# Performance work log

Hardware: AMD Instinct MI355X
Metric: run time of the kernel (lower is better)

## Reference

```python
import numpy as np
import jax
import jax.numpy as jnp
from jax import lax

D_MODEL = 1024
BATCH = 4
SEQ = 8192
DEPTH = 1

HEAD_DIM = 64
NSA_HEADS = 8
NSA_KV_HEADS = 2
NSA_GROUP = NSA_HEADS // NSA_KV_HEADS
MOBA_HEADS = 8
D_NSA = NSA_HEADS * HEAD_DIM
D_NSA_KV = NSA_KV_HEADS * HEAD_DIM
D_MOBA = MOBA_HEADS * HEAD_DIM
D_MIX = D_NSA + D_MOBA
N_NSA_BRANCHES = 3
ROPE_THETA = 500000.0
ROPE_DIM = HEAD_DIM // 4
CMP_BLOCK = 32
CMP_STRIDE = 16
CMP_HIDDEN = 4 * HEAD_DIM
SEL_BLOCK = 64
SEL_TOPK = 16
WINDOW = 512
NSA_Q_CHUNK = 64
MOBA_BLOCK = 256
MOBA_TOPK = 3
MOBA_Q_CHUNK = 32
LN_EPS = 1e-5
DEEPNORM_ALPHA = (2.0 * DEPTH) ** 0.25
DEEPNORM_BETA = (8.0 * DEPTH) ** -0.25
NEG_BIG = -1e30
POS_BIG = 1e30

PROJ_SIZES = (D_NSA, D_NSA_KV, D_NSA_KV, D_NSA_KV, D_NSA_KV, D_NSA_KV, D_NSA_KV,
              N_NSA_BRANCHES * NSA_HEADS, D_NSA, D_MOBA, D_MOBA, D_MOBA, D_MOBA)
VALUE_SLOTS = (2, 4, 6, 11)
D_PROJ = sum(PROJ_SIZES)
PROJ_OFFSETS = tuple(int(o) for o in np.cumsum(PROJ_SIZES)[:-1])


def rope_tables(T):
    inv_freq = ROPE_THETA ** (-jnp.arange(0, ROPE_DIM, 2, dtype=jnp.float32) / ROPE_DIM)
    ang = jnp.arange(T, dtype=jnp.float32)[:, None] * inv_freq[None, :]
    return jnp.cos(ang), jnp.sin(ang)


def partial_rope(x, cos, sin):
    half = ROPE_DIM // 2
    xr = x[..., :ROPE_DIM].astype(jnp.float32)
    x1, x2 = xr[..., :half], xr[..., half:]
    c = cos[None, :, None, :]
    s = sin[None, :, None, :]
    rot = jnp.concatenate([x1 * c - x2 * s, x2 * c + x1 * s], axis=-1).astype(x.dtype)
    return jnp.concatenate([rot, x[..., ROPE_DIM:]], axis=-1)


def masked_softmax(s, mask):
    s = jnp.where(mask, s.astype(jnp.float32), NEG_BIG)
    m = jnp.max(s, axis=-1, keepdims=True)
    e = jnp.where(mask, jnp.exp(s - m), 0.0)
    d = jnp.sum(e, axis=-1, keepdims=True)
    return e / jnp.where(d > 0, d, 1.0)


def layer_norm(h, gain, bias):
    hf = h.astype(jnp.float32)
    mu = jnp.mean(hf, axis=-1, keepdims=True)
    var = jnp.mean(jnp.square(hf - mu), axis=-1, keepdims=True)
    y = (hf - mu) * lax.rsqrt(var + LN_EPS) * gain.astype(jnp.float32) + bias.astype(jnp.float32)
    return y.astype(h.dtype)


def gather_blocks(blocks, idx):
    return jax.vmap(jax.vmap(lambda bl, ix: bl[ix]))(blocks, idx)


def compress(kv, pos, w1, b1, w2):
    B, T, G, d = kv.shape
    n_per = CMP_BLOCK // CMP_STRIDE
    nc0 = T // CMP_STRIDE
    nc = nc0 - n_per + 1
    ch = kv.reshape(B, nc0, CMP_STRIDE, G, d)
    blocks = jnp.concatenate([ch[:, i:i + nc] for i in range(n_per)], axis=2)
    blocks = blocks + pos[None, None, :, None, :]
    flat = blocks.transpose(0, 3, 1, 2, 4).reshape(B, G, nc, CMP_BLOCK * d)
    return jax.nn.silu(flat @ w1 + b1) @ w2


def nsa_attention(q, k_cmp, v_cmp, k_slc, v_slc, k_win, v_win, gate_logits,
                  cmp_pos_k, cmp_w1_k, cmp_b1_k, cmp_w2_k,
                  cmp_pos_v, cmp_w1_v, cmp_b1_v, cmp_w2_v, cos, sin):
    B, T = q.shape[0], q.shape[1]
    G, R, d = NSA_KV_HEADS, NSA_GROUP, HEAD_DIM
    scale = d ** -0.5

    def to_groups(a):
        return a.reshape(B, T, G, R, d).transpose(0, 2, 3, 1, 4)

    q_raw = to_groups(q)
    q_rot = to_groups(partial_rope(q, cos, sin))

    kc = compress(k_cmp, cmp_pos_k, cmp_w1_k, cmp_b1_k, cmp_w2_k)
    vc = compress(v_cmp, cmp_pos_v, cmp_w1_v, cmp_b1_v, cmp_w2_v)
    nc = kc.shape[2]
    ns = T // SEL_BLOCK
    ks = partial_rope(k_slc, cos, sin).transpose(0, 2, 1, 3).reshape(B, G, ns, SEL_BLOCK, d)
    vs = v_slc.transpose(0, 2, 1, 3).reshape(B, G, ns, SEL_BLOCK, d)
    pad = ((0, 0), (0, 0), (WINDOW, 0), (0, 0))
    kw = jnp.pad(partial_rope(k_win, cos, sin).transpose(0, 2, 1, 3), pad)
    vw = jnp.pad(v_win.transpose(0, 2, 1, 3), pad)
    gates = jax.nn.sigmoid(gate_logits.astype(jnp.float32)).reshape(B, T, G, R, N_NSA_BRANCHES)
    gates = gates.transpose(0, 2, 3, 1, 4)

    c_start = jnp.arange(nc)[:, None] * CMP_STRIDE
    s_start = jnp.arange(ns)[None, :] * SEL_BLOCK
    overlap = ((c_start < s_start + SEL_BLOCK) & (c_start + CMP_BLOCK > s_start)).astype(jnp.float32)
    cmp_end = jnp.arange(nc) * CMP_STRIDE + CMP_BLOCK - 1
    n_sel = min(SEL_TOPK, ns)
    Qc = NSA_Q_CHUNK
    blk_ids = jnp.arange(ns)

    def chunk(c):
        s0 = c * Qc
        t = s0 + jnp.arange(Qc)
        qr = lax.dynamic_slice_in_dim(q_rot, s0, Qc, axis=3)
        qn = lax.dynamic_slice_in_dim(q_raw, s0, Qc, axis=3)
        g = lax.dynamic_slice_in_dim(gates, s0, Qc, axis=3)

        sc = jnp.einsum('bghqd,bgcd->bghqc', qn, kc) * scale
        pc = masked_softmax(sc, cmp_end[None, :] <= t[:, None])
        o_cmp = jnp.einsum('bghqc,bgcd->bghqd', pc.astype(vc.dtype), vc)

        imp = jnp.einsum('bghqc,cs->bgqs', pc, overlap)
        qblk = (t // SEL_BLOCK)[:, None]
        forced = (blk_ids[None, :] == 0) | (blk_ids[None, :] == qblk) | (blk_ids[None, :] == qblk - 1)
        imp = jnp.where(forced, POS_BIG, jnp.where(blk_ids[None, :] > qblk, NEG_BIG, imp))
        _, idx = lax.top_k(imp, n_sel)
        gk = gather_blocks(ks, idx)
        gv = gather_blocks(vs, idx)
        kpos = idx[..., None] * SEL_BLOCK + jnp.arange(SEL_BLOCK)
        ms = (kpos <= t[None, None, :, None, None]).reshape(B, G, 1, Qc, n_sel * SEL_BLOCK)
        ss = jnp.einsum('bghqd,bgqnld->bghqnl', qr, gk) * scale
        ps = masked_softmax(ss.reshape(B, G, R, Qc, n_sel * SEL_BLOCK), ms)
        ps = ps.reshape(ss.shape).astype(gv.dtype)
        o_slc = jnp.einsum('bghqnl,bgqnld->bghqd', ps, gv)

        kwin = lax.dynamic_slice_in_dim(kw, s0, Qc + WINDOW, axis=2)
        vwin = lax.dynamic_slice_in_dim(vw, s0, Qc + WINDOW, axis=2)
        kpos_w = (s0 - WINDOW + jnp.arange(Qc + WINDOW))[None, :]
        mw = (kpos_w <= t[:, None]) & (kpos_w > t[:, None] - WINDOW) & (kpos_w >= 0)
        sw = jnp.einsum('bghqd,bgkd->bghqk', qr, kwin) * scale
        pw = masked_softmax(sw, mw).astype(vwin.dtype)
        o_win = jnp.einsum('bghqk,bgkd->bghqd', pw, vwin)

        o = g[..., 0:1] * o_cmp + g[..., 1:2] * o_slc + g[..., 2:3] * o_win
        return o.astype(q.dtype)

    out = lax.map(chunk, jnp.arange(T // Qc))
    return out.transpose(1, 0, 4, 2, 3, 5).reshape(B, T, D_NSA)


def moba_attention(q, k, v, cos, sin):
    B, T = q.shape[0], q.shape[1]
    H, d, MB = MOBA_HEADS, HEAD_DIM, MOBA_BLOCK
    scale = d ** -0.5
    nb = max(-(-T // MB), 2)
    Tp = nb * MB
    pad = ((0, 0), (0, Tp - T), (0, 0), (0, 0))
    qp = jnp.pad(partial_rope(q, cos, sin), pad).transpose(0, 2, 1, 3)
    kp = jnp.pad(partial_rope(k, cos, sin), pad).transpose(0, 2, 1, 3)
    vp = jnp.pad(v, pad).transpose(0, 2, 1, 3)
    kb = kp.reshape(B, H, nb, MB, d)
    vb = vp.reshape(B, H, nb, MB, d)
    kmean = jnp.mean(kb.astype(jnp.float32), axis=3)
    k_top = min(MOBA_TOPK, nb - 1)
    Qc = MOBA_Q_CHUNK
    blk_ids = jnp.arange(nb)

    def chunk(c):
        s0 = c * Qc
        own = s0 // MB
        t = s0 + jnp.arange(Qc)
        qc = lax.dynamic_slice_in_dim(qp, s0, Qc, axis=2)
        sg = jnp.einsum('bhqd,bhnd->bhqn', qc.astype(jnp.float32), kmean)
        sg = jnp.where(blk_ids < own, sg, NEG_BIG)
        _, idx = lax.top_k(sg, k_top)
        valid = idx < own
        gk = gather_blocks(kb, idx)
        gv = gather_blocks(vb, idx)
        sp = jnp.einsum('bhqd,bhqnld->bhqnl', qc, gk).reshape(B, H, Qc, k_top * MB)
        mp = jnp.broadcast_to(valid[..., None], (B, H, Qc, k_top, MB)).reshape(B, H, Qc, k_top * MB)
        ko = lax.dynamic_slice_in_dim(kp, own * MB, MB, axis=2)
        vo = lax.dynamic_slice_in_dim(vp, own * MB, MB, axis=2)
        so = jnp.einsum('bhqd,bhld->bhql', qc, ko)
        mo = jnp.broadcast_to((own * MB + jnp.arange(MB))[None, :] <= t[:, None], so.shape)
        s = jnp.concatenate([sp, so], axis=-1) * scale
        m = jnp.concatenate([mp, mo], axis=-1)
        p = masked_softmax(s, m).astype(v.dtype)
        pp = p[..., :k_top * MB].reshape(B, H, Qc, k_top, MB)
        o = jnp.einsum('bhqnl,bhqnld->bhqd', pp, gv) + jnp.einsum('bhql,bhld->bhqd', p[..., k_top * MB:], vo)
        return o.astype(q.dtype)

    out = lax.map(chunk, jnp.arange(Tp // Qc))
    return out.transpose(1, 0, 3, 2, 4).reshape(B, Tp, D_MOBA)[:, :T]


def hybrid_layer(x, w_in, cmp_pos_k, cmp_w1_k, cmp_b1_k, cmp_w2_k,
                 cmp_pos_v, cmp_w1_v, cmp_b1_v, cmp_w2_v, w_out, ln_gain, ln_bias, cos, sin):
    B, T, _ = x.shape
    proj = x @ w_in
    (nsa_q, nsa_kc, nsa_vc, nsa_ks, nsa_vs, nsa_kw, nsa_vw, nsa_g, nsa_z,
     moba_q, moba_k, moba_v, moba_z) = jnp.split(proj, list(PROJ_OFFSETS), axis=-1)

    def heads(a, h):
        return a.reshape(B, T, h, HEAD_DIM)

    y_nsa = nsa_attention(heads(nsa_q, NSA_HEADS),
                          heads(nsa_kc, NSA_KV_HEADS), heads(nsa_vc, NSA_KV_HEADS),
                          heads(nsa_ks, NSA_KV_HEADS), heads(nsa_vs, NSA_KV_HEADS),
                          heads(nsa_kw, NSA_KV_HEADS), heads(nsa_vw, NSA_KV_HEADS),
                          nsa_g, cmp_pos_k, cmp_w1_k, cmp_b1_k, cmp_w2_k,
                          cmp_pos_v, cmp_w1_v, cmp_b1_v, cmp_w2_v, cos, sin)
    y_moba = moba_attention(heads(moba_q, MOBA_HEADS), heads(moba_k, MOBA_HEADS),
                            heads(moba_v, MOBA_HEADS), cos, sin)
    y = jnp.concatenate([y_nsa * jax.nn.silu(nsa_z), y_moba * jax.nn.silu(moba_z)], axis=-1)
    sub = y @ w_out
    return layer_norm(DEEPNORM_ALPHA * x + sub, ln_gain, ln_bias)


def setup_inputs(seed: int = 0) -> dict:
    key = jax.random.key(seed)
    ks = jax.random.split(key, 13)
    f32 = jnp.float32
    col_scale = np.ones((D_PROJ,), np.float32)
    starts = (0,) + PROJ_OFFSETS
    for slot in VALUE_SLOTS:
# ... rest of the reference not shown
```

## Files before the change

kernel.hip:

```cpp
#include <hip/hip_runtime.h>
#include <hip/hip_cooperative_groups.h>
#include <cstdio>
#include <cstdint>
namespace cg = cooperative_groups;
#define DI __device__ __forceinline__
namespace pg8 {
#define PG8_LAS __attribute__((address_space(3)))
typedef unsigned short bf16_t;
typedef short bf16x8 __attribute__((ext_vector_type(8)));
typedef float f32x4 __attribute__((ext_vector_type(4)));
typedef unsigned u32x4 __attribute__((ext_vector_type(4)));
constexpr int BM = 256, BK = 64, HALF = 128, HTB = HALF * BK * 2  , STAGE_BYTES = 8 * HTB, NXCD = 8, WGM = 8;

__host__ __device__ __forceinline__ int lds_byte(int r, int c) { const int st = (r >> 4) * 2 + (c >> 5), rr = r & 15, cc = c & 31, ob = rr * 64 + cc * 2; return st * 1024 + (ob ^ (((ob >> 9) & 1) << 5)); }
__host__ __device__ __forceinline__ void stage_rc(int b, int& R, int& C) { const int st = b / 1024, sb = b % 1024, swz = sb ^ (((sb >> 9) & 1) << 5); R = (st >> 1) * 16 + swz / 64; C = (st & 1) * 32 + (swz % 64) / 2; }
__host__ __device__ __forceinline__ int perm32(int rho) { const int n = rho >> 4, i = rho & 15; return 8 * (i >> 2) + 4 * n + (i & 3); }

struct Unit { int pm, pn; };
struct Gemm { const bf16_t* A; const bf16_t* Bt; int M, N, K; };

struct StaticOrder {
    int nM, nN, nwg, G, c;
    __host__ __device__ void init(int M, int N, int G_, int c_) { nM = M / BM; nN = N / BM; nwg = nM * nN; G = G_; c = c_; }
    __host__ __device__ bool next(int i, Unit& u) const {
// ... 445 lines not shown
            const int nc2 = c - 2;
            const unsigned k0 = (lane >= 1 && lane <= nc2) ? __float_as_uint(v0) + 1u : 0u, k1 = (lane + 64 <= nc2) ? __float_as_uint(v1) + 1u : 0u;
            unsigned lo = 1u, hb = 0x7f800002u; unsigned long long m0 = 0ull, m1 = 0ull; bool exact = false;
            while (hb - lo > 1u) {
                const unsigned mid = lo + ((hb - lo) >> 1);
                m0 = __ballot(k0 >= mid); m1 = __ballot(k1 >= mid);
                const int cnt = __popcll(m0) + __popcll(m1);
                if (cnt == 13) { exact = true; break; }
                if (cnt > 13) lo = mid; else hb = mid;
            }
            if (!exact) {
                const unsigned long long gg0 = __ballot(k0 > lo), gg1 = __ballot(k1 > lo), e0 = __ballot(k0 == lo), e1 = __ballot(k1 == lo);
                const int need = 13 - __popcll(gg0) - __popcll(gg1);
                const unsigned long long lt = (1ull << lane) - 1ull;
                const int r0 = __popcll(e0 & lt), r1 = __popcll(e0) + __popcll(e1 & lt);
                m0 = gg0 | __ballot(k0 == lo && r0 < need); m1 = gg1 | __ballot(k1 == lo && r1 < need);
            }
            s0 = m0 | 1ull; s1 = m1;
            if (c - 1 < 64) s0 |= 1ull << (c - 1); else s1 |= 1ull << (c - 65);
            if (c < 64) s0 |= 1ull << c; else s1 |= 1ull << (c - 64);
        }
        if (lane == 0) { LAS unsigned* sp = selb + (8 * wid + q2) * 4; sp[0] = (unsigned)s0; sp[1] = (unsigned)(s0 >> 32); sp[2] = (unsigned)s1; sp[3] = (unsigned)(s1 >> 32); }
    }
    const unsigned sb0 = selb[(8 * wid + qi) * 4 + 0], sb1 = selb[(8 * wid + qi) * 4 + 1], sb2 = selb[(8 * wid + qi) * 4 + 2], sb3 = selb[(8 * wid + qi) * 4 + 3];
    load_q(qr, P.QR() + qoff, hi);
    const bf16_t* ks = P.KS() + (size_t)(b * 2 + g) * SEQ * 64; const bf16_t* vs = P.VS() + (size_t)(b * 2 + g) * SEQ * 64;
    float mneg = 0.f; bool has = false; l = 0.f; zero2(o);
    TILE_LOOP(c + 1, ks + (size_t)i * 4096, vs + (size_t)i * 4096, true,
              { klo = 0; const unsigned w = i < 32 ? sb0 : i < 64 ? sb1 : i < 96 ? sb2 : sb3; khi = (i == c) ? (tq - 64 * c) : (((w >> (i & 31)) & 1u) ? 63 : -1); },
              tile_online2(slot, qr, klo, khi, mneg, has, l, o, lane, r32, hi));
    l += xhalf(l);
    { const float f = l > 0.f ? g1 / l : 0.f;
#pragma unroll
      for (int r = 0; r < 16; ++r) { otl[r * 512] += f * o[0][r]; otl[(16 + r) * 512] += f * o[1][r]; } }
    const bf16_t* kw = P.KW() + (size_t)(b * 2 + g) * SEQ * 64; const bf16_t* vw = P.VW() + (size_t)(b * 2 + g) * SEQ * 64;
    const int j0 = c > 8 ? c - 8 : 0;
    mneg = 0.f; has = false; l = 0.f; zero2(o);
    TILE_LOOP(c - j0 + 1, kw + (size_t)(j0 + i) * 4096, vw + (size_t)(j0 + i) * 4096, true,
              { const int base = 64 * (j0 + i); klo = tq - 511 - base; khi = tq - base; },
              tile_online2(slot, qr, klo, khi, mneg, has, l, o, lane, r32, hi));
    l += xhalf(l);
    { const float f = l > 0.f ? g2 / l : 0.f;
#pragma unroll
      for (int r = 0; r < 16; ++r) { o[0][r] = otl[r * 512] + f * o[0][r]; o[1][r] = otl[(16 + r) * 512] + f * o[1][r]; } }
    write_y(o, 1.0f, P.ZS() + row * 1024 + H * 64, P.Y() + row * 1024 + H * 64, hi);
}
constexpr int LCAP = 8192;
DI void moba_select_item(const AP& P, lptr lds, int b, int h, int own, int wid, int lane, int tid) {
    const int r32 = lane & 31, hi = lane >> 5;
    const int tq = 256 * own + 32 * wid + r32, bh = b * 8 + h;
    unsigned bits = 0u;
    if (own <= 3) bits = (1u << own) - 1u;
    else {
        bf16x8 qr[4]; load_q(qr, P.MQ() + ((size_t)bh * SEQ + tq) * 64, hi);
        { const int j = tid >> 4, d4 = (tid & 15) * 4;
          const f32x4 km = *(const f32x4*)(P.KM() + ((size_t)bh * 32 + j) * 64 + d4);
          const unsigned h01 = pg8::cvtpk(km[0], km[1]), h23 = pg8::cvtpk(km[2], km[3]);
          const unsigned l01 = pg8::cvtpk(km[0] - bf_lo(h01), km[1] - bf_hi(h01)), l23 = pg8::cvtpk(km[2] - bf_lo(h23), km[3] - bf_hi(h23));
          const int off = (d4 >> 3) * 1024 + j * 16 + (d4 & 7) * 2;
          *(LAS u32x2*)(lds + off) = (u32x2){h01, h23}; *(LAS u32x2*)(lds + 16384 + off) = (u32x2){l01, l23}; }
        __syncthreads();
        f32x16 sg;
#pragma unroll
        for (int r = 0; r < 16; ++r) sg[r] = 0.f;
        { lcptr kb = lds + hi * 1024 + r32 * 16;
#pragma unroll
          for (int d0 = 0; d0 < 4; ++d0) { const bf16x8 a = *(const LAS bf16x8*)(kb + d0 * 2048), a2 = *(const LAS bf16x8*)(kb + 16384 + d0 * 2048); sg = MFMA32(a, qr[d0], sg); sg = MFMA32(a2, qr[d0], sg); } }
#pragma unroll
        for (int r = 0; r < 16; ++r) if (crow(r, hi) >= own) sg[r] = -INFINITY;
#pragma unroll
        for (int rd = 0; rd < 3; ++rd) {
            float best = sg[0]; int bj = crow(0, hi);
#pragma unroll
            for (int r = 1; r < 16; ++r) if (sg[r] > best) { best = sg[r]; bj = crow(r, hi); }
            const float ob = xhalf(best); const int oj = __shfl_xor(bj, 32);
            if (ob > best || (ob == best && oj < bj)) { best = ob; bj = oj; }
            if (best > -INFINITY) bits |= 1u << bj;
#pragma unroll
            for (int r = 0; r < 16; ++r) if (crow(r, hi) == bj) sg[r] = -INFINITY;
        }
        __syncthreads();
    }
    unsigned* cnt = P.CNT() + bh * 32; unsigned* list = P.LIST() + (size_t)bh * 32 * LCAP;
    for (int j = 0; j < own; ++j) {
        const bool sel = (hi == 0) && ((bits >> j) & 1u);
        const unsigned long long mask = __ballot(sel);
        if (mask) {
            const int first = __ffsll((long long)mask) - 1;
            unsigned base = 0u;
            if (lane == first) base = atomicAdd(cnt + j, (unsigned)__popcll(mask));
            base = __shfl(base, first);
            if (sel) list[(size_t)j * LCAP + base + __popcll(mask & ((1ull << lane) - 1ull))] = ((unsigned)tq << 2) | (unsigned)__popc(bits & ((1u << j) - 1u));
        }
    }
}
DI void moba_past_item(const AP& P, lptr lds, int bhj, int g, int wid, int lane) {
    const int r32 = lane & 31, hi = lane >> 5, bh = bhj >> 5, j = bhj & 31;
    const unsigned cnt = P.CNT()[bhj], idx = 256u * g + 32u * wid + r32;
    const bool valid = idx < cnt;
    const unsigned e = P.LIST()[(size_t)bhj * LCAP + (valid ? idx : 256u * g)];
    const int tq = (int)(e >> 2), slot = (int)(e & 3u);
    bf16x8 qr[4]; load_q(qr, P.MQ() + ((size_t)bh * SEQ + tq) * 64, hi);
    const bf16_t* mk = P.MK() + ((size_t)bh * SEQ + 256 * j) * 64; const bf16_t* mv = P.MV() + ((size_t)bh * SEQ + 256 * j) * 64;
    float mneg = 0.f, l = 0.f; bool has = false; f32x16 o[2]; zero2(o);
    TILE_LOOP(4, mk + (size_t)i * 4096, mv + (size_t)i * 4096, true, { klo = 0; khi = valid ? 63 : -1; }, tile_online2(slot, qr, klo, khi, mneg, has, l, o, lane, r32, hi));
    l += xhalf(l);
    if (valid) {
        const size_t prow = ((size_t)bh * SEQ + tq) * 3 + slot;
        bf16_t* po = P.PO() + prow * 64;
#pragma unroll
        for (int dh = 0; dh < 2; ++dh)
#pragma unroll
            for (int gq = 0; gq < 4; ++gq) { u32x2 w; w.x = pg8::cvtpk(o[dh][4 * gq], o[dh][4 * gq + 1]); w.y = pg8::cvtpk(o[dh][4 * gq + 2], o[dh][4 * gq + 3]); *(u32x2*)(po + 32 * dh + 8 * gq + 4 * hi) = w; }
        if (hi == 0) { float* pm = (float*)P.PML() + prow * 2; pm[0] = -mneg; pm[1] = l; }
    }
}
DI void moba_own_item(const AP& P, lptr lds, int b, int h, int own, int wid, int lane) {
    const int r32 = lane & 31, hi = lane >> 5;
    const int tq = 256 * own + 32 * wid + r32, bh = b * 8 + h;
    const size_t hb = (size_t)bh * SEQ * 64;
    const size_t row = (size_t)b * SEQ + tq;
    bf16x8 qr[4]; load_q(qr, P.MQ() + hb + (size_t)tq * 64, hi);
    float mneg = 0.f, l = 0.f; bool has = false; f32x16 o[2]; zero2(o);
    const int np = own < 3 ? own : 3;
    if (np > 0) {
        const size_t prow = ((size_t)bh * SEQ + tq) * 3;
        const float* pm = P.PML() + prow * 2;
        float mm[3], ll[3];
#pragma unroll
        for (int s = 0; s < 3; ++s) { mm[s] = s < np ? pm[2 * s] : -INFINITY; ll[s] = s < np ? pm[2 * s + 1] : 0.f; }
        const float mx = fmaxf(fmaxf(mm[0], mm[1]), mm[2]);
        mneg = -mx; has = true;
#pragma unroll
        for (int s = 0; s < 3; ++s) if (s < np) {
            const float w = __builtin_amdgcn_exp2f(mm[s] - mx);
            if (hi == 0) l += ll[s] * w;
            const bf16_t* po = P.PO() + (prow + s) * 64;
#pragma unroll
            for (int dh = 0; dh < 2; ++dh)
#pragma unroll
                for (int gq = 0; gq < 4; ++gq) { const u32x2 z = *(const u32x2*)(po + 32 * dh + 8 * gq + 4 * hi);
                    o[dh][4 * gq] += w * bf_lo(z.x); o[dh][4 * gq + 1] += w * bf_hi(z.x); o[dh][4 * gq + 2] += w * bf_lo(z.y); o[dh][4 * gq + 3] += w * bf_hi(z.y); }
        }
    }
    const bf16_t* mk = P.MK() + hb + (size_t)own * 256 * 64; const bf16_t* mv = P.MV() + hb + (size_t)own * 256 * 64;
    TILE_LOOP(4, mk + (size_t)i * 4096, mv + (size_t)i * 4096, true, { klo = 0; khi = 32 * wid + r32 - 64 * i; }, tile_online2(slot, qr, klo, khi, mneg, has, l, o, lane, r32, hi));
    l += xhalf(l);
    write_y(o, l > 0.f ? 1.0f / l : 0.f, P.ZS() + row * 1024 + 512 + h * 64, P.Y() + row * 1024 + 512 + h * 64, hi);
}
}
using att::lptr; using att::lcptr;
using pg8::bf16_t; using pg8::bf16x8; using pg8::u32x4; using pg8::f32x4;
constexpr int NWAVES = 8, NTHREADS = 512;
constexpr int BATCH = 4, T = 8192, DM = 1024, M = BATCH * T;
constexpr int NPROJ = 4096;
constexpr float LN_EPS = 1e-5f;
constexpr size_t MiB = 1u << 20;
constexpr size_t WS_CTL = 0;
constexpr size_t WS_ROPE = 1 * MiB;
constexpr size_t WS_B1P = WS_ROPE + 512 * 1024;
constexpr size_t WS_KM = 2 * MiB;
constexpr size_t WS_KCC = WS_KM + 256 * 1024;
constexpr size_t WS_VCC = WS_KCC + 512 * 1024;
constexpr size_t WS_W2T = WS_VCC + 512 * 1024;
constexpr size_t WS_W1T = 4 * MiB;
constexpr size_t WS_WOT = 6 * MiB;
constexpr size_t WS_WT = 8 * MiB;
constexpr size_t WS_XB = 16 * MiB;
constexpr size_t WS_Y = WS_XB;
constexpr size_t WS_QN = 80 * MiB, WS_QR = 112 * MiB;
constexpr size_t WS_KC = 144 * MiB, WS_VC = 152 * MiB, WS_KS = 160 * MiB, WS_VS = 168 * MiB, WS_KW = 176 * MiB, WS_VW = 184 * MiB;
constexpr size_t WS_ZS = 192 * MiB;
constexpr size_t WS_MQ = 256 * MiB, WS_MK = 288 * MiB, WS_MV = 320 * MiB;
constexpr size_t WS_GT = 352 * MiB;
constexpr size_t WS_LIST = 356 * MiB;
constexpr size_t WS_PO = 388 * MiB;
constexpr size_t WS_PML = 484 * MiB;
constexpr size_t WS_END = 490 * MiB;
constexpr int CW_CNT = 8192;
constexpr int LDS_BYTES = 136192;
constexpr int LDS_MISC = 135168;
constexpr int CW_BAR = 1024; static_assert(1024 + 3456 <= 8192, "barrier words below the list counters");

static_assert(WS_QN == (80ull << 20) && WS_QR == (112ull << 20) && WS_KCC == (2ull << 20) + 256 * 1024 && WS_VCC == (2ull << 20) + 768 * 1024 && WS_KS == (160ull << 20) && WS_VS == (168ull << 20) && WS_KW == (176ull << 20) && WS_VW == (184ull << 20) && WS_ZS == (192ull << 20) && WS_MQ == (256ull << 20) && WS_MK == (288ull << 20) && WS_MV == (320ull << 20) && WS_GT == (352ull << 20) && WS_KM == (2ull << 20) && WS_Y == (16ull << 20) && WS_KC == (144ull << 20) && WS_VC == (152ull << 20) && WS_ROPE == (1ull << 20) && WS_CTL + CW_CNT * 4 == 32768 && WS_LIST == (356ull << 20) && WS_PO == (388ull << 20) && WS_PML == (484ull << 20), "AP / EpiProj offsets");
struct Args { const float* in[13]; float* out; unsigned char* ws; int ph_lo, ph_hi; };

DI unsigned pk2(float lo, float hi) { return pg8::cvtpk(lo, hi); }
template <class Map> DI void transpose_item(const float* W, int ldw, Map srccol, bf16_t* WT, int K, LAS float* scr, int kb, int nb, int lane) {
    const int k0 = 64 * kb, n0 = 32 * nb; const int sc = srccol(n0 + (lane & 31));
#pragma unroll 8
    for (int i = 0; i < 32; ++i) { const int kk = 2 * i + (lane >> 5); scr[kk * 33 + (lane & 31)] = sc >= 0 ? W[(size_t)(k0 + kk) * ldw + sc] : 0.f; }
    asm volatile("s_waitcnt lgkmcnt(0)" ::: "memory");
    const int c = lane & 7;
#pragma unroll
    for (int j = 0; j < 4; ++j) { const int n = (lane >> 3) + 8 * j; const LAS float* s = scr + (8 * c) * 33 + n;
        u32x4 o; o.x = pk2(s[0 * 33], s[1 * 33]); o.y = pk2(s[2 * 33], s[3 * 33]); o.z = pk2(s[4 * 33], s[5 * 33]); o.w = pk2(s[6 * 33], s[7 * 33]);
        *(u32x4*)(WT + (size_t)(n0 + n) * K + k0 + 8 * c) = o; }
    asm volatile("s_waitcnt lgkmcnt(0)" ::: "memory");
}
struct MapIdent { DI int operator()(int n) const { return n; } };
struct MapProj { DI int operator()(int n) const { return n < 1280 ? n : n < 3840 ? n + 24 : n < 3864 ? n - 2560 : -1; } };
DI float wave_sum(float v) {
#pragma unroll
    for (int o = 1; o < 64; o <<= 1) v += __shfl_xor(v, o);
    return v;
}
DI void sincos_d(double a, double& s, double& c) {
    const double q = __builtin_rint(a * 0.63661977236758134308);
    double r = __builtin_fma(-q, 1.57079632679489655800e+00, a); r = __builtin_fma(-q, 6.12323399573676603587e-17, r);
    const double r2 = r * r;
    double ps = -1.0 / 1307674368000.0; ps = ps * r2 + 1.0 / 6227020800.0; ps = ps * r2 - 1.0 / 39916800.0; ps = ps * r2 + 1.0 / 362880.0; ps = ps * r2 - 1.0 / 5040.0; ps = ps * r2 + 1.0 / 120.0; ps = ps * r2 - 1.0 / 6.0; ps = ps * r2 * r + r;
    double pc = 1.0 / 20922789888000.0; pc = pc * r2 - 1.0 / 87178291200.0; pc = pc * r2 + 1.0 / 479001600.0; pc = pc * r2 - 1.0 / 3628800.0; pc = pc * r2 + 1.0 / 40320.0; pc = pc * r2 - 1.0 / 720.0; pc = pc * r2 + 1.0 / 24.0; pc = pc * r2 - 0.5; pc = pc * r2 + 1.0;
    const int qi = (int)((long long)q & 3);
    s = (qi == 0) ? ps : (qi == 1) ? pc : (qi == 2) ? -ps : -pc;
    c = (qi == 0) ? pc : (qi == 1) ? -ps : (qi == 2) ? -pc : ps;
}
#define XB_TMO      128
#define XB_XCNT(j)  (256  + 64 * (j))
#define XB_XSUB(j)  (1280 + 64 * (j))
#define XB_XGEN(j)  (2304 + 64 * (j))
#define XB_TOP      3328
#define XB_TOPGEN   3392
#define XCD_BAR_WORDS 3456
#define XB_SPIN_CAP (1u << 18)

__device__ __forceinline__ unsigned xb_ld(unsigned* p)              { return __hip_atomic_load(p, __ATOMIC_RELAXED, __HIP_MEMORY_SCOPE_AGENT); }
__device__ __forceinline__ unsigned xb_add(unsigned* p, unsigned v) { return __hip_atomic_fetch_add(p, v, __ATOMIC_RELAXED, __HIP_MEMORY_SCOPE_AGENT); }
__device__ __forceinline__ unsigned xb_xcc_id() { return (unsigned)__builtin_amdgcn_s_getreg((3 << 11) | 20) & 0xFu; }
#define XB_SPIN(cond, bar) do { unsigned _sp = 0; while (cond) { __builtin_amdgcn_s_sleep(1); \
    if ((++_sp & 255u) == 0u) { if (xb_ld(&(bar)[XB_TMO])) break; if (_sp > XB_SPIN_CAP) { atomicAdd(&(bar)[XB_TMO], 1u); break; } } } } while (0)

struct XcdBarrier {
    unsigned* bar; unsigned x;
    volatile LAS unsigned* st;
};

__device__ __forceinline__ XcdBarrier xcd_barrier_post(unsigned* bar, volatile LAS unsigned* st) {
    XcdBarrier b; b.bar = bar; b.x = xb_xcc_id(); b.st = st;
    if (threadIdx.x == 0) (void)xb_add(&bar[XB_XCNT(b.x)], 1u);
    return b;
}
__device__ __forceinline__ void xcd_barrier_complete(unsigned* bar, unsigned x, unsigned& nloc, unsigned& nx) {
    const unsigned G = gridDim.x * gridDim.y * gridDim.z;
    unsigned sum, cnt, mine, sp = 0u;
    for (;;) {
        sum = 0u; cnt = 0u; mine = 0u;
#pragma unroll
        for (unsigned j = 0; j < 16; ++j) { const unsigned c = xb_ld(&bar[XB_XCNT(j)]); sum += c; cnt += (c > 0u) ? 1u : 0u; mine = (j == x) ? c : mine; }
        if (sum == G) break;
        __builtin_amdgcn_s_sleep(1);
        if ((++sp & 255u) == 0u) { if (xb_ld(&bar[XB_TMO])) break; if (sp > XB_SPIN_CAP) { atomicAdd(&bar[XB_TMO], 1u); break; } }
    }
    nloc = mine > 0u ? mine : 1u; nx = cnt > 0u ? cnt : 1u;
}

__device__ __forceinline__ void xcd_barrier(const XcdBarrier& b) {
    asm volatile("s_waitcnt vmcnt(0)" ::: "memory");
    __syncthreads();
    if (threadIdx.x == 0) {
        unsigned* bar = b.bar;
        __builtin_amdgcn_s_waitcnt(0);
        unsigned nloc = b.st[0], nx = b.st[1];
        if (nloc == 0u) { xcd_barrier_complete(bar, b.x, nloc, nx); b.st[0] = nloc; b.st[1] = nx; }
        const unsigned old = xb_add(&bar[XB_XSUB(b.x)], 1u);
        const unsigned gen = old / nloc;
        if (old + 1u == (gen + 1u) * nloc) {
            __builtin_amdgcn_fence(__ATOMIC_RELEASE, "agent");
            asm volatile("s_waitcnt vmcnt(0)" ::: "memory");
            const unsigned og = xb_add(&bar[XB_TOP], 1u);
            const unsigned tg = og / nx;
            if (og + 1u == (tg + 1u) * nx) xb_add(&bar[XB_TOPGEN], 1u);
            else XB_SPIN(xb_ld(&bar[XB_TOPGEN]) == tg, bar);
            __builtin_amdgcn_fence(__ATOMIC_ACQUIRE, "agent");
            xb_add(&bar[XB_XGEN(b.x)], 1u);
            asm volatile("s_waitcnt vmcnt(0)" ::: "memory");
        } else {
            XB_SPIN(xb_ld(&bar[XB_XGEN(b.x)]) == gen, bar);
            __builtin_amdgcn_fence(__ATOMIC_ACQUIRE, "agent");
            asm volatile("s_waitcnt vmcnt(0)" ::: "memory");
        }
    }
    __syncthreads();
}

struct Frame { lptr lds; int tid, lane, wave, G, bx; };

DI void p0_prep(const Args& a, const Frame& F) {
    unsigned char* ws = a.ws;
    LAS float* scr = (LAS float*)(F.lds + F.wave * 16384);
    const int gw = F.bx * NWAVES + F.wave, NGW = F.G * NWAVES;
    if (F.bx == 0) { for (int i = F.tid; i < CW_CNT + 1024; i += NTHREADS) ((unsigned*)(ws + WS_CTL))[i] = 0u; }
    constexpr int I0 = 16 * 128, I1 = 16 * 32, I2 = 32 * 8, I3 = 4 * 2, I4 = 128;
    constexpr int NITEMS = I0 + I1 + 2 * I2 + 2 * I3 + I4;
    for (int it = gw; it < NITEMS; it += NGW) {
        int r = it;
        if (r < I0) { transpose_item(a.in[1], 3864, MapProj(), (bf16_t*)(ws + WS_WT), 1024, scr, r / 128, r % 128, F.lane); continue; } r -= I0;
        if (r < I1) { transpose_item(a.in[10], 1024, MapIdent(), (bf16_t*)(ws + WS_WOT), 1024, scr, r / 32, r % 32, F.lane); continue; } r -= I1;
        if (r < 2 * I2) { const int kv = r / I2; r %= I2; transpose_item(a.in[kv ? 7 : 3], 256, MapIdent(), (bf16_t*)(ws + WS_W1T) + (size_t)kv * 256 * 2048, 2048, scr, r / 8, r % 8, F.lane); continue; } r -= 2 * I2;
        if (r < 2 * I3) { const int kv = r / I3; r %= I3; transpose_item(a.in[kv ? 9 : 5], 64, MapIdent(), (bf16_t*)(ws + WS_W2T) + (size_t)kv * 64 * 256, 256, scr, r / 2, r % 2, F.lane); continue; } r -= 2 * I3;
        {
            float* pp = (float*)(ws + WS_B1P) + (size_t)r * 512;
#pragma unroll
            for (int e = 0; e < 8; ++e) { const int idx = e * 64 + F.lane, kv = idx >> 8, n = idx & 255; const float* pos = a.in[kv ? 6 : 2]; const float* w1 = a.in[kv ? 7 : 3];
                float s = 0.f;
#pragma unroll
                for (int k = 0; k < 16; ++k) s += pos[16 * r + k] * w1[(size_t)(16 * r + k) * 256 + n];
                pp[idx] = s; }
        }
    }
    { const f32x4* x4 = (const f32x4*)a.in[0]; u32x4* xb = (u32x4*)(ws + WS_XB); const size_t n8 = (size_t)M * DM / 8, stride = (size_t)F.G * NTHREADS;
      for (size_t i = (size_t)F.bx * NTHREADS + F.tid; i < n8; i += stride) { const f32x4 v0 = x4[2 * i], v1 = x4[2 * i + 1]; u32x4 o; o.x = pk2(v0[0], v0[1]); o.y = pk2(v0[2], v0[3]); o.z = pk2(v1[0], v1[1]); o.w = pk2(v1[2], v1[3]); xb[i] = o; } }
    { float* rp = (float*)(ws + WS_ROPE);
      for (int i = F.bx * NTHREADS + F.tid; i < T * 8; i += F.G * NTHREADS) { const int t = i >> 3, f = i & 7;
          const float invf = f == 0 ? 1.0f : f == 1 ? 0.19392274f : f == 2 ? 0.03760603f : f == 3 ? 0.0072926646f : f == 4 ? 0.0014142136f : f == 5 ? 0.0002742482f : f == 6 ? 5.318296e-05f : 1.0313386e-05f;
          const float ang = (float)t * invf; double s, c; sincos_d((double)ang, s, c);
          rp[t * 16 + f] = (float)c; rp[t * 16 + 8 + f] = (float)s; } }
}
DI void p2_compress_item(const Args& a, const Frame& F, int item) {
    unsigned char* ws = a.ws;
    const int kv = item >> 6, bg = (item >> 3) & 7, ib = item & 7;
    const bf16_t* src = (const bf16_t*)(ws + (kv ? WS_VC : WS_KC)) + (size_t)bg * T * 64;
    const bf16_t* w1t = (const bf16_t*)(ws + WS_W1T) + (size_t)kv * 256 * 2048;
    const bf16_t* w2t = (const bf16_t*)(ws + WS_W2T) + (size_t)kv * 64 * 256;
    bf16_t* dst = (bf16_t*)(ws + (kv ? WS_VCC : WS_KCC)) + (size_t)bg * 512 * 64;
    LAS float* b1p = (LAS float*)(F.lds);
    LAS float* red = (LAS float*)(F.lds + 1024);
    LAS bf16_t* Hs = (LAS bf16_t*)(F.lds + 4096);
    const int lane = F.lane, wid = F.wave, r32 = lane & 31, hi = lane >> 5;
    { const int n = F.tid & 255, half = F.tid >> 8; const float* pp = (const float*)(ws + WS_B1P) + kv * 256 + n; float s = 0.f;
      for (int j = 0; j < 64; ++j) s += pp[(size_t)(half * 64 + j) * 512];
      red[half * 256 + n] = s; }
    __syncthreads();
    if (F.tid < 256) b1p[F.tid] = red[F.tid] + red[256 + F.tid] + a.in[kv ? 8 : 4][F.tid];
    __syncthreads();
    att::f32x16 acc0, acc1;
#pragma unroll
    for (int r = 0; r < 16; ++r) { acc0[r] = 0.f; acc1[r] = 0.f; }
    { int i0 = 64 * ib + r32, i1 = i0 + 32; i0 = i0 < 510 ? i0 : 510; i1 = i1 < 510 ? i1 : 510;
      const bf16_t* a0p = src + (size_t)i0 * 16 * 64 + 8 * hi; const bf16_t* a1p = src + (size_t)i1 * 16 * 64 + 8 * hi; const bf16_t* bp = w1t + (size_t)(32 * wid + r32) * 2048 + 8 * hi;
#pragma unroll 4
      for (int s = 0; s < 128; ++s) { const bf16x8 fa0 = *(const bf16x8*)(a0p + 16 * s), fa1 = *(const bf16x8*)(a1p + 16 * s), fb = *(const bf16x8*)(bp + 16 * s);
          acc0 = MFMA32(fa0, fb, acc0); acc1 = MFMA32(fa1, fb, acc1); } }
    { const int n = 32 * wid + r32; const float bb = b1p[n];
#pragma unroll
      for (int r = 0; r < 16; ++r) { const int i = att::crow(r, hi);
          Hs[i * 264 + n] = (bf16_t)(pg8::cvtpk(pg8::silu_f(acc0[r] + bb), 0.f) & 0xffffu); Hs[(i + 32) * 264 + n] = (bf16_t)(pg8::cvtpk(pg8::silu_f(acc1[r] + bb), 0.f) & 0xffffu); } }
    __syncthreads();
    if (wid < 4) {
        const int rt = wid >> 1, ct = wid & 1; att::f32x16 acc2;
#pragma unroll
        for (int r = 0; r < 16; ++r) acc2[r] = 0.f;
#pragma unroll
        for (int s = 0; s < 16; ++s) { const bf16x8 fa = *(const LAS bf16x8*)(Hs + (32 * rt + r32) * 264 + 16 * s + 8 * hi), fb = *(const bf16x8*)(w2t + (size_t)(32 * ct + r32) * 256 + 16 * s + 8 * hi);
            acc2 = MFMA32(fa, fb, acc2); }
#pragma unroll
        for (int r = 0; r < 16; ++r) { const int i = 64 * ib + 32 * rt + att::crow(r, hi); dst[(size_t)i * 64 + 32 * ct + r32] = (bf16_t)(pg8::cvtpk(acc2[r], 0.f) & 0xffffu); }
    }
    __syncthreads();
}
DI void p2_kmean_item(const Args& a, const Frame& F, int item) {
    const bf16_t* mk = (const bf16_t*)(a.ws + WS_MK) + (size_t)item * 256 * 64;
    const int c = F.lane & 7, rg = F.lane >> 3; float s[8];
#pragma unroll
    for (int i = 0; i < 8; ++i) s[i] = 0.f;
#pragma unroll 4
    for (int p = 0; p < 32; ++p) { const u32x4 v = *(const u32x4*)(mk + (size_t)(8 * p + rg) * 64 + 8 * c);
        s[0] += att::bf_lo(v.x); s[1] += att::bf_hi(v.x); s[2] += att::bf_lo(v.y); s[3] += att::bf_hi(v.y); s[4] += att::bf_lo(v.z); s[5] += att::bf_hi(v.z); s[6] += att::bf_lo(v.w); s[7] += att::bf_hi(v.w); }
#pragma unroll
    for (int i = 0; i < 8; ++i) { s[i] += __shfl_xor(s[i], 8); s[i] += __shfl_xor(s[i], 16); s[i] += __shfl_xor(s[i], 32); }
    if (rg == 0) { float* o = (float*)(a.ws + WS_KM) + (size_t)item * 64 + 8 * c;
        *(f32x4*)o = (f32x4){s[0], s[1], s[2], s[3]} * (1.0f / 256.0f); *(f32x4*)(o + 4) = (f32x4){s[4], s[5], s[6], s[7]} * (1.0f / 256.0f); }
}
DI void p5_ln(const Args& a, const Frame& F) {
    const int gw = F.bx * NWAVES + F.wave, NGW = F.G * NWAVES;
    const f32x4* gn = (const f32x4*)a.in[11] + F.lane; const f32x4* bs = (const f32x4*)a.in[12] + F.lane;
    for (int r = gw; r < M; r += NGW) {
        f32x4* xr = (f32x4*)(a.out + (size_t)r * DM) + F.lane; f32x4 v[4]; float s = 0.f;
#pragma unroll
        for (int j = 0; j < 4; ++j) { v[j] = xr[64 * j]; s += (v[j][0] + v[j][1]) + (v[j][2] + v[j][3]); }
        const float mean = wave_sum(s) * (1.0f / DM); float s2 = 0.f;
#pragma unroll
        for (int j = 0; j < 4; ++j) { v[j] = v[j] - mean; s2 += (v[j][0] * v[j][0] + v[j][1] * v[j][1]) + (v[j][2] * v[j][2] + v[j][3] * v[j][3]); }
        const float rstd = 1.0f / sqrtf(wave_sum(s2) * (1.0f / DM) + LN_EPS);
#pragma unroll
        for (int j = 0; j < 4; ++j) xr[64 * j] = v[j] * rstd * gn[64 * j] + bs[64 * j];
    }
}
__global__ void __launch_bounds__(NTHREADS, 2) hymba_fwd(Args args) {
    extern __shared__ __attribute__((aligned(16))) unsigned char lds_raw[];
    cg::grid_group grid = cg::this_grid();
    Frame F; F.lds = (lptr)lds_raw; F.tid = threadIdx.x; F.lane = F.tid & 63; F.wave = __builtin_amdgcn_readfirstlane(F.tid >> 6); F.G = gridDim.x; F.bx = blockIdx.x;
    unsigned char* ws = args.ws;
    const int lo = args.ph_lo, hi = args.ph_hi;
    if (F.tid < 2) ((LAS unsigned*)(F.lds + LDS_MISC))[F.tid] = 0u;
    __syncthreads();
    XcdBarrier xbar; xbar.bar = nullptr; xbar.x = 0; xbar.st = nullptr;
#define IN(k) (lo <= (k) && (k) < hi)
#define SEAM(k) do { if (IN(k) && IN((k) + 1)) { if ((k) == 0 || !USE_XCD_BARRIER) grid.sync(); else xcd_barrier(xbar); } } while (0)
#ifndef USE_XCD_BARRIER
#define USE_XCD_BARRIER 1
#endif
#ifndef REPEAT_MASK
#define REPEAT_MASK 0
#endif
#define NREP(k) (((REPEAT_MASK) >> (k)) & 1 ? 2 : 1)
    for (int rep = 0; rep < NREP(0); ++rep) { if (rep) { if (USE_XCD_BARRIER) xcd_barrier(xbar); else grid.sync(); }
    if (IN(0)) { p0_prep(args, F); }
    }
    SEAM(0);
    if (USE_XCD_BARRIER && IN(0) && IN(1)) xbar = xcd_barrier_post((unsigned*)(ws + WS_CTL) + CW_BAR, (volatile LAS unsigned*)(F.lds + LDS_MISC));
    for (int rep = 0; rep < NREP(1); ++rep) { if (rep) { if (USE_XCD_BARRIER) xcd_barrier(xbar); else grid.sync(); }
    if (IN(1)) {
        pg8::Gemm g{(const bf16_t*)(ws + WS_XB), (const bf16_t*)(ws + WS_WT), M, NPROJ, DM}; pg8::StaticOrder S; S.init(M, NPROJ, F.G, F.bx);
        pg8::EpiProj E{ws};
        pg8::gemm_phase<pg8::EpiProj, pg8::StaticOrder, true, true>((PG8_LAS unsigned char*)F.lds, g, S, E);
    }
    }
    SEAM(1);
    for (int rep = 0; rep < NREP(2); ++rep) { if (rep) { if (USE_XCD_BARRIER) xcd_barrier(xbar); else grid.sync(); }
    if (IN(2)) {
        for (int it = F.bx; it < 128; it += F.G) p2_compress_item(args, F, it);
        const int gw = ((F.bx + F.G - 128 % F.G) % F.G) * NWAVES + F.wave;
        for (int it = gw; it < 1024; it += F.G * NWAVES) p2_kmean_item(args, F, it);
    }
    }
    SEAM(2);
    const att::AP P{ws};
    if (IN(3)) {
        for (int it = F.bx; it < 1024; it += F.G) { const int own = it & 31, bh = it >> 5; if (own > 0) att::moba_select_item(P, F.lds, bh >> 3, bh & 7, own, F.wave, F.lane, F.tid); }
    }
    SEAM(3);
    for (int rep = 0; rep < NREP(4); ++rep) { if (rep) { if (USE_XCD_BARRIER) xcd_barrier(xbar); else grid.sync(); }
    if (IN(4)) {
        LAS unsigned* pre = (LAS unsigned*)(F.lds + 70656);
        LAS unsigned* qw = (LAS unsigned*)(F.lds + 66560);
        if (F.wave == 0) {
            const unsigned* cnt = P.CNT(); unsigned loc[16]; unsigned s = 0u;
#pragma unroll
            for (int k = 0; k < 16; ++k) { loc[k] = (cnt[16 * F.lane + k] + 255u) >> 8; s += loc[k]; }
            unsigned inc = s;
#pragma unroll
            for (int o = 1; o < 64; o <<= 1) { const unsigned v = __shfl_up(inc, o); if (F.lane >= o) inc += v; }
            unsigned run = inc - s;
#pragma unroll
            for (int k = 0; k < 16; ++k) { pre[16 * F.lane + k] = run; run += loc[k]; }
            if (F.lane == 63) pre[1024] = run;
        }
        __syncthreads();
        const unsigned ntot = pre[1024];
        unsigned* qctr = (unsigned*)(ws + WS_CTL) + 8 + rep;
        for (;;) {
            if (F.tid == 0) *qw = atomicAdd(qctr, 1u);
            __syncthreads();
            const unsigned n = *qw;
            __syncthreads();
            if (n >= ntot) break;
            int lo_ = 0, hi_ = 1024;
            while (hi_ - lo_ > 1) { const int mid = (lo_ + hi_) >> 1; if (pre[mid] <= n) lo_ = mid; else hi_ = mid; }
            att::moba_past_item(P, F.lds, lo_, (int)(n - pre[lo_]), F.wave, F.lane);
        }
    }
    }
    SEAM(4);
    for (int rep = 0; rep < NREP(5); ++rep) { if (rep) { if (USE_XCD_BARRIER) xcd_barrier(xbar); else grid.sync(); }
    if (IN(5)) {
        unsigned* qctr = (unsigned*)(ws + WS_CTL) + rep;
        LAS unsigned* qw = (LAS unsigned*)(F.lds + 66560);
        for (;;) {
            if (F.tid == 0) *qw = atomicAdd(qctr, 1u);
            __syncthreads();
            const unsigned n = *qw;
            __syncthreads();
            if (n >= 2048u) break;
            if (n < 1024u) { const int c = 127 - (int)(n >> 3), bg = (int)(n & 7); att::nsa_item(P, F.lds, bg >> 1, bg & 1, c, F.wave, F.lane); }
            else { const unsigned k = n - 1024u; const int own = 31 - (int)(k >> 5), bh = (int)(k & 31); att::moba_own_item(P, F.lds, bh >> 3, bh & 7, own, F.wave, F.lane); }
        }
    }
    }
    SEAM(5);
    for (int rep = 0; rep < NREP(6); ++rep) { if (rep) { if (USE_XCD_BARRIER) xcd_barrier(xbar); else grid.sync(); }
    if (IN(6)) {
        pg8::Gemm g{(const bf16_t*)(ws + WS_Y), (const bf16_t*)(ws + WS_WOT), M, DM, DM}; pg8::StaticOrder S; S.init(M, DM, F.G, F.bx);
        pg8::EpiOut E{args.in[0], args.out, 1.189207115002721f};
        pg8::gemm_phase<pg8::EpiOut, pg8::StaticOrder, true, true>((PG8_LAS unsigned char*)F.lds, g, S, E);
    }
    SEAM(6);
    if (IN(7)) p5_ln(args, F);
    }
#undef IN
#undef SEAM
}
#ifndef N_LAUNCHES
#define N_LAUNCHES 1
#endif
extern "C" void kernel_launch(void* const* d_in, const int* in_sizes, int n_in, void* d_out, int out_size, void* d_ws, size_t ws_size, hipStream_t stream) {
    static int grid = 0;
    if (grid == 0) {
        if (n_in != 13 || in_sizes[0] != M * DM || out_size != M * DM || ws_size < WS_END) { fprintf(stderr, "kernel_launch: unexpected shapes (n_in %d, in0 %d, out %d, ws %zu)\n", n_in, n_in > 0 ? in_sizes[0] : -1, out_size, ws_size); grid = -1; return; }
        int dev = 0, cus = 0, per_cu = 0;
        (void)hipGetDevice(&dev); (void)hipDeviceGetAttribute(&cus, hipDeviceAttributeMultiprocessorCount, dev);
        if (hipFuncSetAttribute((const void*)hymba_fwd, hipFuncAttributeMaxDynamicSharedMemorySize, LDS_BYTES) != hipSuccess) { fprintf(stderr, "kernel_launch: hipFuncSetAttribute failed\n"); grid = -1; return; }
        if (hipOccupancyMaxActiveBlocksPerMultiprocessor(&per_cu, (const void*)hymba_fwd, NTHREADS, LDS_BYTES) != hipSuccess || per_cu < 1) { fprintf(stderr, "kernel_launch: occupancy query failed (%d)\n", per_cu); (void)hipGetLastError(); per_cu = 1; }
        grid = cus * (per_cu < 1 ? 1 : 1);
    }
    if (grid < 0) return;
    Args a{};
    for (int i = 0; i < 13; ++i) a.in[i] = (const float*)d_in[i];
    a.out = (float*)d_out; a.ws = (unsigned char*)d_ws;
#if N_LAUNCHES == 1
    a.ph_lo = 0; a.ph_hi = 8;
    void* kargs[] = {&a};
    hipError_t e = hipLaunchCooperativeKernel((const void*)hymba_fwd, dim3(grid), dim3(NTHREADS), kargs, LDS_BYTES, stream);
    if (e != hipSuccess) fprintf(stderr, "cooperative launch failed: %s (grid %d)\n", hipGetErrorString(e), grid);
#else
    for (int p = 0; p < 8; ++p) { a.ph_lo = p; a.ph_hi = p + 1; hipLaunchKernelGGL(hymba_fwd, dim3(grid), dim3(NTHREADS), LDS_BYTES, stream, a); }
#endif
}
```

Baseline: 1.545 ms.

## Aggregate MoBA list atomics per block, split compress items finer, reorder phase 2

Result: faster. 1.447 ms (-6.3%).

```diff
diff --git a/kernel.hip b/kernel.hip
--- a/kernel.hip
+++ b/kernel.hip
@@ -551,17 +551,26 @@
         __syncthreads();
     }
     unsigned* cnt = P.CNT() + bh * 32; unsigned* list = P.LIST() + (size_t)bh * 32 * LCAP;
+    LAS unsigned* wcnt = (LAS unsigned*)(lds + 32768);
+    LAS unsigned* gbase = (LAS unsigned*)(lds + 32768 + 1024);
+    for (int j = 0; j < own; ++j) {
+        const unsigned long long mask = __ballot((hi == 0) && ((bits >> j) & 1u));
+        if (lane == 0) wcnt[wid * 32 + j] = (unsigned)__popcll(mask);
+    }
+    __syncthreads();
+    if (tid < own) {
+        unsigned run = 0u;
+#pragma unroll
+        for (int w = 0; w < 8; ++w) { const unsigned c = wcnt[w * 32 + tid]; wcnt[w * 32 + tid] = run; run += c; }
+        gbase[tid] = run ? atomicAdd(cnt + tid, run) : 0u;
+    }
+    __syncthreads();
     for (int j = 0; j < own; ++j) {
         const bool sel = (hi == 0) && ((bits >> j) & 1u);
         const unsigned long long mask = __ballot(sel);
-        if (mask) {
-            const int first = __ffsll((long long)mask) - 1;
-            unsigned base = 0u;
-            if (lane == first) base = atomicAdd(cnt + j, (unsigned)__popcll(mask));
-            base = __shfl(base, first);
-            if (sel) list[(size_t)j * LCAP + base + __popcll(mask & ((1ull << lane) - 1ull))] = ((unsigned)tq << 2) | (unsigned)__popc(bits & ((1u << j) - 1u));
-        }
-    }
+        if (sel) list[(size_t)j * LCAP + gbase[j] + wcnt[wid * 32 + j] + __popcll(mask & ((1ull << lane) - 1ull))] = ((unsigned)tq << 2) | (unsigned)__popc(bits & ((1u << j) - 1u));
+    }
+    __syncthreads();
 }
 DI void moba_past_item(const AP& P, lptr lds, int bhj, int g, int wid, int lane) {
     const int r32 = lane & 31, hi = lane >> 5, bh = bhj >> 5, j = bhj & 31;
@@ -652,7 +661,7 @@
 constexpr int CW_BAR = 1024; static_assert(1024 + 3456 <= 8192, "barrier words below the list counters");
 
 static_assert(WS_QN == (80ull << 20) && WS_QR == (112ull << 20) && WS_KCC == (2ull << 20) + 256 * 1024 && WS_VCC == (2ull << 20) + 768 * 1024 && WS_KS == (160ull << 20) && WS_VS == (168ull << 20) && WS_KW == (176ull << 20) && WS_VW == (184ull << 20) && WS_ZS == (192ull << 20) && WS_MQ == (256ull << 20) && WS_MK == (288ull << 20) && WS_MV == (320ull << 20) && WS_GT == (352ull << 20) && WS_KM == (2ull << 20) && WS_Y == (16ull << 20) && WS_KC == (144ull << 20) && WS_VC == (152ull << 20) && WS_ROPE == (1ull << 20) && WS_CTL + CW_CNT * 4 == 32768 && WS_LIST == (356ull << 20) && WS_PO == (388ull << 20) && WS_PML == (484ull << 20), "AP / EpiProj offsets");
-struct Args { const float* in[13]; float* out; unsigned char* ws; int ph_lo, ph_hi; };
+struct Args { const float* in[13]; float* out; unsigned char* ws; int ph_lo, ph_hi, rep, pad; };
 
 DI unsigned pk2(float lo, float hi) { return pg8::cvtpk(lo, hi); }
 template <class Map> DI void transpose_item(const float* W, int ldw, Map srccol, bf16_t* WT, int K, LAS float* scr, int kb, int nb, int lane) {
@@ -787,7 +796,7 @@
 }
 DI void p2_compress_item(const Args& a, const Frame& F, int item) {
     unsigned char* ws = a.ws;
-    const int kv = item >> 6, bg = (item >> 3) & 7, ib = item & 7;
+    const int kv = item >> 7, bg = (item >> 4) & 7, ib = item & 15;
     const bf16_t* src = (const bf16_t*)(ws + (kv ? WS_VC : WS_KC)) + (size_t)bg * T * 64;
     const bf16_t* w1t = (const bf16_t*)(ws + WS_W1T) + (size_t)kv * 256 * 2048;
     const bf16_t* w2t = (const bf16_t*)(ws + WS_W2T) + (size_t)kv * 64 * 256;
@@ -797,33 +806,37 @@
     LAS bf16_t* Hs = (LAS bf16_t*)(F.lds + 4096);
     const int lane = F.lane, wid = F.wave, r32 = lane & 31, hi = lane >> 5;
     { const int n = F.tid & 255, half = F.tid >> 8; const float* pp = (const float*)(ws + WS_B1P) + kv * 256 + n; float s = 0.f;
+#pragma unroll 16
       for (int j = 0; j < 64; ++j) s += pp[(size_t)(half * 64 + j) * 512];
       red[half * 256 + n] = s; }
+    att::f32x16 acc0;
+#pragma unroll
+    for (int r = 0; r < 16; ++r) acc0[r] = 0.f;
+    { int i0 = 32 * ib + r32; i0 = i0 < 510 ? i0 : 510;
+      const bf16_t* a0p = src + (size_t)i0 * 16 * 64 + 8 * hi; const bf16_t* bp = w1t + (size_t)(32 * wid + r32) * 2048 + 8 * hi;
+      for (int s0 = 0; s0 < 128; s0 += 8) {
+          bf16x8 fa[8], fb[8];
+#pragma unroll
+          for (int u = 0; u < 8; ++u) { fa[u] = *(const bf16x8*)(a0p + 16 * (s0 + u)); fb[u] = *(const bf16x8*)(bp + 16 * (s0 + u)); }
+#pragma unroll
+          for (int u = 0; u < 8; ++u) acc0 = MFMA32(fa[u], fb[u], acc0);
+      } }
     __syncthreads();
     if (F.tid < 256) b1p[F.tid] = red[F.tid] + red[256 + F.tid] + a.in[kv ? 8 : 4][F.tid];
     __syncthreads();
-    att::f32x16 acc0, acc1;
-#pragma unroll
-    for (int r = 0; r < 16; ++r) { acc0[r] = 0.f; acc1[r] = 0.f; }
-    { int i0 = 64 * ib + r32, i1 = i0 + 32; i0 = i0 < 510 ? i0 : 510; i1 = i1 < 510 ? i1 : 510;
-      const bf16_t* a0p = src + (size_t)i0 * 16 * 64 + 8 * hi; const bf16_t* a1p = src + (size_t)i1 * 16 * 64 + 8 * hi; const bf16_t* bp = w1t + (size_t)(32 * wid + r32) * 2048 + 8 * hi;
-#pragma unroll 4
-      for (int s = 0; s < 128; ++s) { const bf16x8 fa0 = *(const bf16x8*)(a0p + 16 * s), fa1 = *(const bf16x8*)(a1p + 16 * s), fb = *(const bf16x8*)(bp + 16 * s);
-          acc0 = MFMA32(fa0, fb, acc0); acc1 = MFMA32(fa1, fb, acc1); } }
     { const int n = 32 * wid + r32; const float bb = b1p[n];
 #pragma unroll
-      for (int r = 0; r < 16; ++r) { const int i = att::crow(r, hi);
-          Hs[i * 264 + n] = (bf16_t)(pg8::cvtpk(pg8::silu_f(acc0[r] + bb), 0.f) & 0xffffu); Hs[(i + 32) * 264 + n] = (bf16_t)(pg8::cvtpk(pg8::silu_f(acc1[r] + bb), 0.f) & 0xffffu); } }
+      for (int r = 0; r < 16; ++r) { const int i = att::crow(r, hi); Hs[i * 264 + n] = (bf16_t)(pg8::cvtpk(pg8::silu_f(acc0[r] + bb), 0.f) & 0xffffu); } }
     __syncthreads();
-    if (wid < 4) {
-        const int rt = wid >> 1, ct = wid & 1; att::f32x16 acc2;
+    if (wid < 2) {
+        const int ct = wid; att::f32x16 acc2;
 #pragma unroll
         for (int r = 0; r < 16; ++r) acc2[r] = 0.f;
 #pragma unroll
-        for (int s = 0; s < 16; ++s) { const bf16x8 fa = *(const LAS bf16x8*)(Hs + (32 * rt + r32) * 264 + 16 * s + 8 * hi), fb = *(const bf16x8*)(w2t + (size_t)(32 * ct + r32) * 256 + 16 * s + 8 * hi);
+        for (int s = 0; s < 16; ++s) { const bf16x8 fa = *(const LAS bf16x8*)(Hs + r32 * 264 + 16 * s + 8 * hi), fb = *(const bf16x8*)(w2t + (size_t)(32 * ct + r32) * 256 + 16 * s + 8 * hi);
             acc2 = MFMA32(fa, fb, acc2); }
 #pragma unroll
-        for (int r = 0; r < 16; ++r) { const int i = 64 * ib + 32 * rt + att::crow(r, hi); dst[(size_t)i * 64 + 32 * ct + r32] = (bf16_t)(pg8::cvtpk(acc2[r], 0.f) & 0xffffu); }
+        for (int r = 0; r < 16; ++r) { const int i = 32 * ib + att::crow(r, hi); dst[(size_t)i * 64 + 32 * ct + r32] = (bf16_t)(pg8::cvtpk(acc2[r], 0.f) & 0xffffu); }
     }
     __syncthreads();
 }
@@ -888,9 +901,8 @@
     SEAM(1);
     for (int rep = 0; rep < NREP(2); ++rep) { if (rep) { if (USE_XCD_BARRIER) xcd_barrier(xbar); else grid.sync(); }
     if (IN(2)) {
-        for (int it = F.bx; it < 128; it += F.G) p2_compress_item(args, F, it);
-        const int gw = ((F.bx + F.G - 128 % F.G) % F.G) * NWAVES + F.wave;
-        for (int it = gw; it < 1024; it += F.G * NWAVES) p2_kmean_item(args, F, it);
+        for (int it = F.bx * NWAVES + F.wave; it < 1024; it += F.G * NWAVES) p2_kmean_item(args, F, it);
+        for (int it = F.bx; it < 256; it += F.G) p2_compress_item(args, F, it);
     }
     }
     SEAM(2);
@@ -917,7 +929,7 @@
         }
         __syncthreads();
         const unsigned ntot = pre[1024];
-        unsigned* qctr = (unsigned*)(ws + WS_CTL) + 8 + rep;
+        unsigned* qctr = (unsigned*)(ws + WS_CTL) + 8 + rep + args.rep;
         for (;;) {
             if (F.tid == 0) *qw = atomicAdd(qctr, 1u);
             __syncthreads();
@@ -933,7 +945,7 @@
     SEAM(4);
     for (int rep = 0; rep < NREP(5); ++rep) { if (rep) { if (USE_XCD_BARRIER) xcd_barrier(xbar); else grid.sync(); }
     if (IN(5)) {
-        unsigned* qctr = (unsigned*)(ws + WS_CTL) + rep;
+        unsigned* qctr = (unsigned*)(ws + WS_CTL) + rep + args.rep;
         LAS unsigned* qw = (LAS unsigned*)(F.lds + 66560);
         for (;;) {
             if (F.tid == 0) *qw = atomicAdd(qctr, 1u);
@@ -981,6 +993,10 @@
     void* kargs[] = {&a};
     hipError_t e = hipLaunchCooperativeKernel((const void*)hymba_fwd, dim3(grid), dim3(NTHREADS), kargs, LDS_BYTES, stream);
     if (e != hipSuccess) fprintf(stderr, "cooperative launch failed: %s (grid %d)\n", hipGetErrorString(e), grid);
+#ifdef PROBE_RELAUNCH
+    a.ph_lo = PROBE_RELAUNCH; a.ph_hi = PROBE_RELAUNCH_END; a.rep = 1;
+    (void)hipLaunchCooperativeKernel((const void*)hymba_fwd, dim3(grid), dim3(NTHREADS), kargs, LDS_BYTES, stream);
+#endif
 #else
     for (int p = 0; p < 8; ++p) { a.ph_lo = p; a.ph_hi = p + 1; hipLaunchKernelGGL(hymba_fwd, dim3(grid), dim3(NTHREADS), LDS_BYTES, stream, a); }
 #endif
```
